# Performance work log

Measured on AMD Instinct MI355X. Metric: run time of the kernel, lower is better.

Reference implementation:

```python
import jax, jax.numpy as jnp
from jax import lax

D_MODEL = 1024
BATCH = 16
SEQ = 4096
DEPTH = 1
DEC_BATCH = 32
DEC_SEQ = 64
PAST_LEN = 2048

CHUNK = 64
D_HG = 512
HG_HEADS = 4
HG_DK = 128
HG_DV = 128
D_SW = 512
SW_HEADS = 8
SW_KV = 2
SW_GROUP = SW_HEADS // SW_KV
SW_HD = 64
WINDOW = 128
N_WIN = WINDOW // CHUNK
D_FF = 2816
D_IN = 4 * D_HG + (SW_HEADS + 2 * SW_KV) * SW_HD
N_MOD = 9
EPS = 1e-6


def rmsnorm(x, g):
    xf = x.astype(jnp.float32)
    y = xf * lax.rsqrt(jnp.mean(xf * xf, axis=-1, keepdims=True) + EPS)
    return (y * g.astype(jnp.float32)).astype(x.dtype)


def adaln(c, w, b):
    m = jax.nn.silu(c) @ w + b
    return jnp.split(m[:, None, :], N_MOD, axis=-1)


def modulate(x, g, shift, scale):
    return rmsnorm(x, g) * (1.0 + scale) + shift


def swiglu(h, w_up, w_down):
    gate, up = jnp.split(h @ w_up, 2, axis=-1)
    return (jax.nn.silu(gate) * up) @ w_down


def hgrn_lower_bound(lb_logits, layer):
    p = jax.nn.softmax(lb_logits.astype(jnp.float32), axis=0)
    return jnp.cumsum(p, axis=0)[layer]


def alibi_slopes():
    return jnp.exp2(-8.0 * jnp.arange(1, SW_HEADS + 1, dtype=jnp.float32) / SW_HEADS)


def in_projection(h, w_in, lb):
    lead = h.shape[:-1]
    o1 = 4 * D_HG
    o2 = o1 + SW_HEADS * SW_HD
    o3 = o2 + SW_KV * SW_HD
    q, f, i, og, sq, sk, sv = jnp.split(h @ w_in, [D_HG, 2 * D_HG, 3 * D_HG, o1, o2, o3], axis=-1)
    forget = lb + (1.0 - lb) * jax.nn.sigmoid(f.astype(jnp.float32))
    heads = lambda t, d: t.reshape(*lead, -1, d)
    hq = heads(jax.nn.silu(q.astype(jnp.float32)), HG_DK)
    hk = heads(1.0 - forget, HG_DK)
    hg = heads(jnp.log(forget), HG_DK)
    hv = heads(i.astype(jnp.float32), HG_DV)
    return hq, hk, hv, hg, heads(og, HG_DV), heads(sq, SW_HD), heads(sk, SW_HD), heads(sv, SW_HD)


def hgrn_chunk(S, q, k, v, g):
    L = q.shape[2]
    b = jnp.cumsum(g, axis=2)
    inter = jnp.einsum('bhtk,bhkv->bhtv', q * jnp.exp(b), S)
    causal = jnp.tril(jnp.ones((L, L), dtype=bool))
    diff = b[:, :, :, None, :] - b[:, :, None, :, :]
    decay = jnp.exp(jnp.where(causal[:, :, None], diff, -jnp.inf))
    A = jnp.einsum('bhtk,bhsk,bhtsk->bhts', q, k, decay)
    o = inter + jnp.einsum('bhts,bhsv->bhtv', A, v)
    b_last = b[:, :, -1:, :]
    S_new = jnp.exp(b_last[:, :, 0, :])[..., None] * S + jnp.einsum('bhsk,bhsv->bhkv', k * jnp.exp(b_last - b), v)
    return S_new, o


def hgrn_prompt(q, k, v, g):
    B, S_len = q.shape[:2]
    nc = S_len // CHUNK
    blocks = lambda t: t.reshape(B, nc, CHUNK, HG_HEADS, t.shape[-1]).transpose(1, 0, 3, 2, 4)
    S0 = jnp.zeros((B, HG_HEADS, HG_DK, HG_DV), jnp.float32)
    S_fin, o = lax.scan(lambda S, inp: hgrn_chunk(S, *inp), S0, (blocks(q), blocks(k), blocks(v), blocks(g)))
    o = o.transpose(1, 0, 3, 2, 4).reshape(B, S_len, HG_HEADS, HG_DV)
    return o, S_fin


def hgrn_readout(o, og, g_norm):
    y = rmsnorm(o, g_norm) * jax.nn.silu(og.astype(jnp.float32))
    return y.reshape(*o.shape[:-2], D_HG)


def sink_attention(q, k, v, q_pos, k_pos, k_valid, sinks):
    B, N, Lq = q.shape[:3]
    qg = q.reshape(B, N, Lq, SW_KV, SW_GROUP, SW_HD)
    s = jnp.einsum('bnqhgd,bnshd->bnhgqs', qg, k).astype(jnp.float32) * (SW_HD ** -0.5)
    slopes = alibi_slopes().reshape(SW_KV, SW_GROUP)
    dist = jnp.abs(q_pos[:, :, None] - k_pos[:, None, :]).astype(jnp.float32)
    s = s - slopes[None, None, :, :, None, None] * dist[None, :, None, None, :, :]
    s = jnp.where(k_valid[None, :, None, None, None, :], s, -jnp.inf)
    sink = sinks.astype(jnp.float32).reshape(SW_KV, SW_GROUP)[None, None, :, :, None, None]
    m = jnp.maximum(jnp.max(s, axis=-1, keepdims=True), sink)
    p = jnp.exp(s - m)
    p = p / (jnp.sum(p, axis=-1, keepdims=True) + jnp.exp(sink - m))
    o = jnp.einsum('bnhgqs,bnshd->bnqhgd', p.astype(v.dtype), v)
    return o.reshape(B, N, Lq, SW_HEADS * SW_HD)


def band_blocks(t):
    B, S_len = t.shape[:2]
    nc = S_len // CHUNK
    tp = jnp.pad(t, ((0, 0), (WINDOW, 0), (0, 0), (0, 0))).reshape(B, nc + N_WIN, CHUNK, SW_KV, SW_HD)
    return jnp.concatenate([tp[:, j:j + nc] for j in range(N_WIN + 1)], axis=2)


def mixer_prompt(h, w_in, lb, g_hgrn, sinks, w_out):
    B, S_len, _ = h.shape
    nc = S_len // CHUNK
    hq, hk, hv, hg, og, sq, sk, sv = in_projection(h, w_in, lb)
    o_hg, S_fin = hgrn_prompt(hq, hk, hv, hg)
    y_hg = hgrn_readout(o_hg, og, g_hgrn)
    q_pos = jnp.arange(nc)[:, None] * CHUNK + jnp.arange(CHUNK)[None, :]
    k_pos = jnp.arange(nc)[:, None] * CHUNK - WINDOW + jnp.arange((N_WIN + 1) * CHUNK)[None, :]
    y_sw = sink_attention(sq.reshape(B, nc, CHUNK, SW_HEADS, SW_HD), band_blocks(sk), band_blocks(sv),
                          q_pos, k_pos, k_pos >= 0, sinks).reshape(B, S_len, D_SW)
    out = jnp.concatenate([y_hg.astype(h.dtype), y_sw.astype(h.dtype)], axis=-1) @ w_out
    return out, S_fin, sk[:, -WINDOW:], sv[:, -WINDOW:]


def mixer_sample(h, S0, k_cache, v_cache, w_in, lb, g_hgrn, sinks, w_out):
    B, L, _ = h.shape
    hq, hk, hv, hg, og, sq, sk, sv = in_projection(h, w_in, lb)
    tr = lambda t: t.transpose(0, 2, 1, 3)
    S_new, o = hgrn_chunk(S0.astype(jnp.float32), tr(hq), tr(hk), tr(hv), tr(hg))
    y_hg = hgrn_readout(tr(o), og, g_hgrn)
    n_cache = k_cache.shape[1]
    k_all = jnp.concatenate([k_cache.astype(sk.dtype), sk], axis=1)
    v_all = jnp.concatenate([v_cache.astype(sv.dtype), sv], axis=1)
    q_pos = (n_cache + jnp.arange(L))[None, :]
    k_pos = jnp.arange(n_cache + L)[None, :]
    y_sw = sink_attention(sq.reshape(B, 1, L, SW_HEADS, SW_HD), k_all[:, None], v_all[:, None],
                          q_pos, k_pos, k_pos >= 0, sinks).reshape(B, L, D_SW)
    out = jnp.concatenate([y_hg.astype(h.dtype), y_sw.astype(h.dtype)], axis=-1) @ w_out
    return out, S_new, k_all[:, -WINDOW:], v_all[:, -WINDOW:]


def block(x, c, mix, w_ada, b_ada, g_ffn1, w_up1, w_down1, g_mix, g_ffn2, w_up2, w_down2):
    sh1, sc1, gt1, sh2, sc2, gt2, sh3, sc3, gt3 = adaln(c, w_ada, b_ada)
    x = x + 0.5 * gt1 * swiglu(modulate(x, g_ffn1, sh1, sc1), w_up1, w_down1)
    m, S_new, k_new, v_new = mix(modulate(x, g_mix, sh2, sc2))
    x = x + gt2 * m
    x = x + 0.5 * gt3 * swiglu(modulate(x, g_ffn2, sh3, sc3), w_up2, w_down2)
    return x, S_new, k_new, v_new


def setup_inputs(seed: int = 0) -> dict:
    key = jax.random.key(seed)
    ks = jax.random.split(key, 24)
    nrm = lambda k, shape, s=1.0: jax.random.normal(k, shape, jnp.float32) * s
    n_win = min(WINDOW, PAST_LEN)
    return {
        'x_prompt': nrm(ks[0], (BATCH, SEQ, D_MODEL)),
        'x_sample': nrm(ks[1], (DEC_BATCH, DEC_SEQ, D_MODEL)),
        'state_hgrn': nrm(ks[2], (DEPTH, DEC_BATCH, HG_HEADS, HG_DK, HG_DV), 0.5),
        'cache_k': nrm(ks[3], (DEPTH, DEC_BATCH, n_win, SW_KV, SW_HD)),
        'cache_v': nrm(ks[4], (DEPTH, DEC_BATCH, n_win, SW_KV, SW_HD)),
        'c_prompt': nrm(ks[5], (BATCH, D_MODEL)),
        'c_sample': nrm(ks[6], (DEC_BATCH, D_MODEL)),
        'w_ada': nrm(ks[7], (DEPTH, D_MODEL, N_MOD * D_MODEL), D_MODEL ** -0.5),
        'b_ada': nrm(ks[8], (DEPTH, N_MOD * D_MODEL), 0.01),
        'g_ffn1': 1.0 + nrm(ks[9], (DEPTH, D_MODEL), 0.02),
        'w_up1': nrm(ks[10], (DEPTH, D_MODEL, 2 * D_FF), D_MODEL ** -0.5),
        'w_down1': nrm(ks[11], (DEPTH, D_FF, D_MODEL), D_FF ** -0.5),
        'g_mix': 1.0 + nrm(ks[12], (DEPTH, D_MODEL), 0.02),
        'w_in': nrm(ks[13], (DEPTH, D_MODEL, D_IN), D_MODEL ** -0.5),
        'lb_logits': nrm(ks[14], (DEPTH + 1, D_HG), 0.1),
        'g_hgrn': 1.0 + nrm(ks[15], (DEPTH, HG_DV), 0.02),
        'sinks': nrm(ks[16], (DEPTH, SW_HEADS), 0.5),
        'w_out': nrm(ks[17], (DEPTH, D_MODEL, D_MODEL), D_MODEL ** -0.5),
        'g_ffn2': 1.0 + nrm(ks[18], (DEPTH, D_MODEL), 0.02),
        'w_up2': nrm(ks[19], (DEPTH, D_MODEL, 2 * D_FF), D_MODEL ** -0.5),
        'w_down2': nrm(ks[20], (DEPTH, D_FF, D_MODEL), D_FF ** -0.5),
        'g_final': 1.0 + nrm(ks[21], (D_MODEL,), 0.02),
    }


def reference(x_prompt, x_sample, state_hgrn, cache_k, cache_v, c_prompt, c_sample,
              w_ada, b_ada, g_ffn1, w_up1, w_down1, g_mix, w_in, lb_logits, g_hgrn, sinks,
              w_out, g_ffn2, w_up2, w_down2, g_final):
    xp, xs = x_prompt, x_sample
    sp_list, kp_list, vp_list, ss_list, ks_list, vs_list = [], [], [], [], [], []
    for l in range(DEPTH):
        lb = hgrn_lower_bound(lb_logits, l)
        ffn = (w_ada[l], b_ada[l], g_ffn1[l], w_up1[l], w_down1[l], g_mix[l], g_ffn2[l], w_up2[l], w_down2[l])
        mix_p = lambda h: mixer_prompt(h, w_in[l], lb, g_hgrn[l], sinks[l], w_out[l])
        mix_s = lambda h: mixer_sample(h, state_hgrn[l], cache_k[l], cache_v[l], w_in[l], lb, g_hgrn[l], sinks[l], w_out[l])
        xp, sp, kp, vp = block(xp, c_prompt, mix_p, *ffn)
        xs, ss, kss, vss = block(xs, c_sample, mix_s, *ffn)
        sp_list.append(sp); kp_list.append(kp); vp_list.append(vp)
        ss_list.append(ss); ks_list.append(kss); vs_list.append(vss)
    y_prompt = rmsnorm(xp, g_final)
    y_sample = rmsnorm(xs, g_final)
    new_state_hgrn_prompt = jnp.stack(sp_list)
    new_cache_k_prompt = jnp.stack(kp_list)
    new_cache_v_prompt = jnp.stack(vp_list)
    new_state_hgrn_sample = jnp.stack(ss_list)
    new_cache_k_sample = jnp.stack(ks_list)
    new_cache_v_sample = jnp.stack(vs_list)
    return (y_prompt, y_sample, new_state_hgrn_prompt, new_cache_k_prompt, new_cache_v_prompt, new_state_hgrn_sample, new_cache_k_sample, new_cache_v_sample)
```

## Files before the change

### kernel.hip

```cpp
#include <hip/hip_runtime.h>
#include <hip/hip_cooperative_groups.h>
#include <cstdio>
namespace cg = cooperative_groups;

#ifndef MK_LAUNCHES
#define MK_LAUNCHES 1
#endif

#define LAS __attribute__((address_space(3)))
typedef unsigned short bf16_t;
typedef short bf16x8 __attribute__((ext_vector_type(8)));
typedef float f32x4 __attribute__((ext_vector_type(4)));
typedef unsigned u32x4 __attribute__((ext_vector_type(4)));
typedef unsigned u32x2 __attribute__((ext_vector_type(2)));

constexpr int TP = 65536, TS = 2048, T = TP + TS, DM = 1024, DFF = 2816, DIN = 2816, NB = 48, NMOD = 9216;
constexpr int LDS_BYTES = 131072 + 8192;
constexpr int NPHASE = 13;

constexpr size_t O_Y = 0, O_STP = (size_t)T * DM, O_CKP = O_STP + 16 * 4 * 16384, O_CVP = O_CKP + 16 * 16384, O_STS = O_CVP + 16 * 16384,
                 O_CKS = O_STS + 32 * 4 * 16384, O_CVS = O_CKS + 32 * 16384;
constexpr size_t W_UP1 = 0, W_DN1 = W_UP1 + (size_t)2 * DFF * DM * 2, W_IN = W_DN1 + (size_t)DM * DFF * 2, W_OUT = W_IN + (size_t)DIN * DM * 2,
                 W_UP2 = W_OUT + (size_t)DM * DM * 2, W_DN2 = W_UP2 + (size_t)2 * DFF * DM * 2, W_MOD = W_DN2 + (size_t)DM * DFF * 2,
                 W_ZERO = W_MOD + (size_t)NB * NMOD * 4, W_H = W_ZERO + 65536, W_BIG = W_H + (size_t)T * DM * 2;
constexpr size_t Z_Q = 0, Z_K = Z_Q + (size_t)T * 512 * 2, Z_V = Z_K + (size_t)T * 512 * 2, Z_OG = Z_V + (size_t)T * 512 * 2, Z_SQ = Z_OG + (size_t)T * 512 * 2,
                 Z_G = Z_SQ + (size_t)T * 512 * 2, Z_SK = Z_G + (size_t)T * 512 * 4, Z_SV = Z_SK + (size_t)T * 128 * 2, Z_END = Z_SV + (size_t)T * 128 * 2;
constexpr size_t W_SSEG = W_BIG + Z_END, W_DSEG = W_SSEG + (size_t)64 * 4 * 16384 * 4, WS_NEED = W_DSEG + (size_t)64 * 4 * 128 * 4;

struct Params {
    const float *x_p, *x_s, *state, *cache_k, *cache_v, *c_p, *c_s, *w_ada, *b_ada, *g_ffn1, *w_up1, *w_down1, *g_mix, *w_in, *lb_logits, *g_hgrn, *sinks, *w_out,
        *g_ffn2, *w_up2, *w_down2, *g_final;
    float* out;
    unsigned char* ws;
    int ph_lo, ph_hi;
};

typedef float f32x2 __attribute__((ext_vector_type(2)));
typedef __bf16 bf16x2_t __attribute__((ext_vector_type(2)));
__device__ __forceinline__ unsigned cvt_pk_bf16(float lo, float hi) { const f32x2 v = {lo, hi}; return __builtin_bit_cast(unsigned, __builtin_convertvector(v, bf16x2_t)); }
__device__ __forceinline__ float bf_lo(unsigned w) { return __uint_as_float(w << 16); }
__device__ __forceinline__ float bf_hi(unsigned w) { return __uint_as_float(w & 0xffff0000u); }
__device__ __forceinline__ float bf2f(bf16_t b) { return __uint_as_float(((unsigned)b) << 16); }
__device__ __forceinline__ float fsilu(float v) { return v * __builtin_amdgcn_rcpf(1.0f + __expf(-v)); }
__device__ __forceinline__ int batch_of_row(int row) { return row < TP ? (row >> 12) : 16 + ((row - TP) >> 6); }

namespace pg8 {
constexpr int BM = 256, BK = 64, HALF = 128, HTB = HALF * BK * 2, STAGE_BYTES = 8 * HTB, NXCD = 8, WGM = 8;
__device__ __forceinline__ int lds_byte(int r, int c) { const int st = (r >> 4) * 2 + (c >> 5), rr = r & 15, cc = c & 31, ob = rr * 64 + cc * 2; return st * 1024 + (ob ^ (((ob >> 9) & 1) << 5)); }
__device__ __forceinline__ void stage_rc(int b, int& R, int& C) { const int st = b / 1024, sb = b % 1024, swz = sb ^ (((sb >> 9) & 1) << 5); R = (st >> 1) * 16 + swz / 64; C = (st & 1) * 32 + (swz % 64) / 2; }
__device__ __forceinline__ int perm32(int rho) { const int n = rho >> 4, i = rho & 15; return 8 * (i >> 2) + 4 * n + (i & 3); }
struct Unit { int pm, pn; };
struct Gemm { const bf16_t* A; const bf16_t* Bt; int M, N, K; };
struct StaticOrder {
    int nM, nN, nwg, G, c;
    __device__ void init(int M, int N, int G_, int c_) { nM = M / BM; nN = N / BM; nwg = nM * nN; G = G_; c = c_; }
    __device__ bool next(int i, Unit& u) const {
        const long L = (long)i * G + c; if (L >= nwg) return false;
        int wgid = (int)L; { const int q = nwg / NXCD, r = nwg % NXCD, xcd = wgid % NXCD, off = wgid / NXCD; wgid = (xcd < r ? xcd * (q + 1) : r * (q + 1) + (xcd - r) * q) + off; }
        const int nig = WGM * nN, gid = wgid / nig, fm = gid * WGM, gsz = (nM - fm) < WGM ? (nM - fm) : WGM;
        u.pm = fm + ((wgid % nig) % gsz); u.pn = (wgid % nig) / gsz; return true;
    }
};

template <class Epi>
__device__ __forceinline__ void gemm_phase(LAS unsigned char* lds, const Gemm g, const StaticOrder& S, const Epi& E) {
    const int tid = threadIdx.x, wid = __builtin_amdgcn_readfirstlane(tid >> 6), lane = tid & 63, wr = wid >> 2, wc = wid & 3, fr = lane & 15, fq = lane >> 4;
    const int K = g.K, nt = K / BK;
    unsigned voffA[2], voffB[2];
#pragma unroll
    for (int i = 0; i < 2; ++i) { int R, C; stage_rc(tid * 16 + i * 8192, R, C); const int Rb = Epi::PERM ? ((R & ~31) + perm32(R & 31)) : R;
        voffA[i] = (unsigned)(R * K + C) * 2u; voffB[i] = (unsigned)(Rb * K + C) * 2u; }
    const size_t kstep = (size_t)(BK * 2);
    const size_t hstep = (size_t)HALF * K * 2;
    const size_t tstep = 2 * hstep;
    const unsigned ldsw = (unsigned)wid * 1024u;
    const int aoff = lds_byte(wr * 64 + fr, fq * 8), boff = lds_byte(wc * 32 + fr, fq * 8);
#define PG8_SA(b, h) (((b) * 2 + (h)) * HTB)
#define PG8_SB(b, h) ((4 + (b) * 2 + (h)) * HTB)
#define PG8_STAGE(bufoff, gbase, voff) do { _Pragma("unroll") for (int _i = 0; _i < 2; ++_i) \
        __builtin_amdgcn_global_load_lds((const unsigned*)((const char*)(gbase) + (voff)[_i]), (LAS unsigned*)(lds + (bufoff) + ldsw + _i * 8192), 16, 0, 0); } while (0)
// ... 29 lines not shown
        for (int t = 0; t < nt; t += 2) {
            const bool last = (t == nt - 2);
            const char* a1 = cA + (size_t)(t + 1) * kstep;
            const char* a2 = last ? nA : cA + (size_t)(t + 2) * kstep; const char* b2 = last ? nB : cB + (size_t)(t + 2) * kstep;
            const char* a3 = a2 + kstep; const char* b3 = b2 + kstep;
            PG8_LDB(B0, 0, 0); PG8_SCHED; PG8_LDA(At, 0, 0); PG8_STAGE(PG8_SA(1, 1), a1 + hstep, voffA);
            PG8_WAIT_L(8); PG8_BAR; PG8_WAIT_L(0); PG8_MMA(0, 0, At, B0); PG8_BAR; PG8_SCHED;
            PG8_LDB(B1, 0, 1); PG8_STAGE(PG8_SB(0, 0), b2, voffB);
            PG8_BAR; PG8_WAIT_L(0); PG8_MMA(0, 1, At, B1); PG8_BAR;
            PG8_LDA(At, 0, 1); PG8_STAGE(PG8_SA(0, 0), a2, voffA);
            PG8_BAR; PG8_WAIT_L(0); PG8_MMA(1, 0, At, B0); PG8_BAR; PG8_SCHED;
            PG8_STAGE(PG8_SB(0, 1), b2 + hstep, voffB);
            PG8_WAIT_V(6); PG8_BAR; PG8_MMA(1, 1, At, B1); PG8_BAR;
            PG8_LDB(B0, 1, 0); PG8_SCHED; PG8_LDA(At, 1, 0); PG8_STAGE(PG8_SA(0, 1), a2 + hstep, voffA);
            PG8_WAIT_L(8); PG8_BAR; PG8_WAIT_L(0); PG8_MMA(0, 0, At, B0); PG8_BAR; PG8_SCHED;
            PG8_LDB(B1, 1, 1); PG8_STAGE(PG8_SB(1, 0), b3, voffB);
            PG8_BAR; PG8_WAIT_L(0); PG8_MMA(0, 1, At, B1); PG8_BAR;
            PG8_LDA(At, 1, 1); PG8_STAGE(PG8_SA(1, 0), a3, voffA);
            PG8_BAR; PG8_WAIT_L(0); PG8_MMA(1, 0, At, B0); PG8_BAR; PG8_SCHED;
            PG8_STAGE(PG8_SB(1, 1), b3 + hstep, voffB);
            PG8_WAIT_V(6); PG8_BAR; PG8_MMA(1, 1, At, B1); PG8_BAR;
        }
        E(acc, cur, wr, wc, fr, fq);
        if (!has_next) break;
#pragma unroll
        for (int a = 0; a < 2; ++a)
#pragma unroll
            for (int b = 0; b < 2; ++b)
#pragma unroll
                for (int m = 0; m < 4; ++m)
#pragma unroll
                    for (int n = 0; n < 2; ++n) acc[a][b][m][n] = (f32x4){0.f, 0.f, 0.f, 0.f};
        cur = nxt; cA = nA; cB = nB; ++ui;
    }
    PG8_WAIT_V(0);
    if (wr == 0) PG8_BAR;
    PG8_BAR;
#undef PG8_SA
#undef PG8_SB
#undef PG8_STAGE
#undef PG8_LDA
#undef PG8_LDB
#undef PG8_MMA
#undef PG8_WAIT_V
#undef PG8_WAIT_L
#undef PG8_BAR
#undef PG8_SCHED
}
}
using pg8::Unit;

struct EpiSwiglu {
    static constexpr bool PERM = true;
    bf16_t* H;
    __device__ __forceinline__ void operator()(const f32x4 (&acc)[2][2][4][2], const Unit& u, int wr, int wc, int fr, int fq) const {
        const int row0 = u.pm * 256 + wr * 64 + fr, col0 = u.pn * 128 + wc * 32 + 8 * fq;
#pragma unroll
        for (int ai = 0; ai < 2; ++ai)
#pragma unroll
            for (int m = 0; m < 4; ++m) {
                bf16_t* rowp = H + (size_t)(row0 + ai * 128 + m * 16) * DFF + col0;
                float v[8];
#pragma unroll
                for (int n = 0; n < 2; ++n)
#pragma unroll
                    for (int j = 0; j < 4; ++j) v[n * 4 + j] = fsilu(acc[ai][0][m][n][j]) * acc[ai][1][m][n][j];
                u32x4 w; w.x = cvt_pk_bf16(v[0], v[1]); w.y = cvt_pk_bf16(v[2], v[3]); w.z = cvt_pk_bf16(v[4], v[5]); w.w = cvt_pk_bf16(v[6], v[7]);
                *(u32x4*)rowp = w;
            }
    }
};
struct EpiResid {
    static constexpr bool PERM = false;
    const float* xa; const float* xb; float* out; const float* gate; float coef;
    __device__ __forceinline__ void operator()(const f32x4 (&acc)[2][2][4][2], const Unit& u, int wr, int wc, int fr, int fq) const {
        const int col0 = u.pn * 256 + wc * 32 + 4 * fq;
#pragma unroll
        for (int ai = 0; ai < 2; ++ai) {
            const int b = u.pm < 256 ? (u.pm >> 4) : 16 + (u.pm - 256) * 4 + ai * 2 + wr;
            const float* gp = gate + (size_t)b * NMOD + col0;
            f32x4 gv[2][2];
#pragma unroll
            for (int bj = 0; bj < 2; ++bj)
#pragma unroll
                for (int n = 0; n < 2; ++n) gv[bj][n] = *(const f32x4*)(gp + bj * 128 + n * 16) * coef;
#pragma unroll
            for (int m = 0; m < 4; ++m) {
                const int row = u.pm * 256 + ai * 128 + wr * 64 + m * 16 + fr;
                const float* bp = (row < TP ? xa + (size_t)row * DM : xb + (size_t)(row - TP) * DM) + col0;
                float* op = out + (size_t)row * DM + col0;
#pragma unroll
                for (int bj = 0; bj < 2; ++bj)
#pragma unroll
                    for (int n = 0; n < 2; ++n) { const f32x4 x = *(const f32x4*)(bp + bj * 128 + n * 16); *(f32x4*)(op + bj * 128 + n * 16) = x + gv[bj][n] * acc[ai][bj][m][n]; }
            }
        }
    }
};
struct EpiInproj {
    static constexpr bool PERM = true;
    unsigned char* big; const float* lbl; float* out;
    __device__ __forceinline__ void store8(bf16_t* p, const f32x4& a, const f32x4& b) const {
        u32x4 w; w.x = cvt_pk_bf16(a[0], a[1]); w.y = cvt_pk_bf16(a[2], a[3]); w.z = cvt_pk_bf16(b[0], b[1]); w.w = cvt_pk_bf16(b[2], b[3]); *(u32x4*)p = w;
    }
    __device__ __forceinline__ void operator()(const f32x4 (&acc)[2][2][4][2], const Unit& u, int wr, int wc, int fr, int fq) const {
        const int row0 = u.pm * 256 + wr * 64 + fr, cw = wc * 32 + 8 * fq;
        const int pn = u.pn;
        if (pn == 2 || pn == 3) {
            bf16_t* zk = (bf16_t*)(big + Z_K); float* zg = (float*)(big + Z_G);
#pragma unroll
            for (int bj = 0; bj < 2; ++bj) {
                const int cc = (pn - 2) * 256 + bj * 128 + cw;
                float lb[8];
#pragma unroll
                for (int j = 0; j < 8; ++j) lb[j] = 1.0f / (1.0f + expf(lbl[512 + cc + j] - lbl[cc + j]));
#pragma unroll
                for (int ai = 0; ai < 2; ++ai)
#pragma unroll
                    for (int m = 0; m < 4; ++m) {
                        const size_t row = (size_t)(row0 + ai * 128 + m * 16);
                        f32x4 kk[2], gg[2];
#pragma unroll
                        for (int n = 0; n < 2; ++n)
#pragma unroll
                            for (int j = 0; j < 4; ++j) {
                                const float f = acc[ai][bj][m][n][j], l = lb[n * 4 + j];
                                const float e = __expf(-f), sg = 1.0f / (1.0f + e);
                                const float forget = l + (1.0f - l) * sg;
                                kk[n][j] = (1.0f - l) * (1.0f - sg);
                                gg[n][j] = logf(forget);
                            }
                        store8(zk + row * 512 + cc, kk[0], kk[1]);
                        *(f32x4*)(zg + row * 512 + cc) = gg[0]; *(f32x4*)(zg + row * 512 + cc + 4) = gg[1];
                    }
            }
        } else if (pn == 10) {
#pragma unroll
            for (int bj = 0; bj < 2; ++bj) {
                bf16_t* z = (bf16_t*)(big + (bj ? Z_SV : Z_SK));
#pragma unroll
                for (int ai = 0; ai < 2; ++ai) {
                    float* cp = nullptr;
                    if (u.pm < 256) { if ((u.pm & 15) == 15 && ai == 1) cp = out + (bj ? O_CVP : O_CKP) + (size_t)(u.pm >> 4) * 16384 + (size_t)(wr * 64) * 128; }
                    else cp = out + (bj ? O_CVS : O_CKS) + (size_t)((u.pm - 256) * 4 + ai * 2 + wr) * 16384 + (size_t)64 * 128;
#pragma unroll
                    for (int m = 0; m < 4; ++m) {
                        const size_t row = (size_t)(row0 + ai * 128 + m * 16);
                        store8(z + row * 128 + cw, acc[ai][bj][m][0], acc[ai][bj][m][1]);
                        if (cp) { float* q = cp + (size_t)(m * 16 + fr) * 128 + cw; *(f32x4*)q = acc[ai][bj][m][0]; *(f32x4*)(q + 4) = acc[ai][bj][m][1]; }
                    }
                }
            }
        } else {
            const bool isq = pn < 2 || pn == 6 || pn == 7;
            const size_t zoff = pn < 2 ? Z_Q : (pn < 6 ? Z_V : (pn < 8 ? Z_OG : Z_SQ));
            const int cbase = (pn & 1) * 256;
            bf16_t* z = (bf16_t*)(big + zoff);
#pragma unroll
            for (int bj = 0; bj < 2; ++bj)
#pragma unroll
                for (int ai = 0; ai < 2; ++ai)
#pragma unroll
                    for (int m = 0; m < 4; ++m) {
                        const size_t row = (size_t)(row0 + ai * 128 + m * 16);
                        f32x4 a = acc[ai][bj][m][0], b = acc[ai][bj][m][1];
                        if (isq) {
#pragma unroll
                            for (int j = 0; j < 4; ++j) { a[j] = fsilu(a[j]); b[j] = fsilu(b[j]); }
                        }
                        store8(z + row * 512 + cbase + bj * 128 + cw, a, b);
                    }
        }
    }
};

__device__ __forceinline__ void cvt_tile(const float* src, bf16_t* dst, int K, int N, int mode, int tile, LAS float* tl) {
    const int tid = threadIdx.x;
    const int ntn = N >> 6, tk = tile / ntn, tn = tile - tk * ntn, k0 = tk * 64, n0 = tn * 64;
#pragma unroll
    for (int i = 0; i < 2; ++i) {
        const int r = (tid >> 4) + 32 * i, c4 = (tid & 15) * 4;
        const f32x4 v = *(const f32x4*)(src + (size_t)(k0 + r) * N + n0 + c4);
        tl[r * 65 + c4 + 0] = v[0]; tl[r * 65 + c4 + 1] = v[1]; tl[r * 65 + c4 + 2] = v[2]; tl[r * 65 + c4 + 3] = v[3];
// ... 10 lines not shown
    __syncthreads();
}

__device__ __forceinline__ void adaln_strip(const Params& p, int strip, LAS unsigned char* lds) {
    LAS float* sc = (LAS float*)lds;
    const int tid = threadIdx.x, col = tid & 63, kg = tid >> 6;
    float acc[NB];
#pragma unroll
    for (int b = 0; b < NB; ++b) acc[b] = 0.f;
    for (int ch = 0; ch < 4; ++ch) {
        __syncthreads();
        for (int e = tid; e < NB * 256; e += 512) {
            const int b = e >> 8, kk = e & 255;
            const float c = b < 16 ? p.c_p[b * DM + ch * 256 + kk] : p.c_s[(b - 16) * DM + ch * 256 + kk];
            sc[kk * NB + b] = c / (1.0f + expf(-c));
        }
        __syncthreads();
        for (int kk = 0; kk < 32; ++kk) {
            const int kl = kg * 32 + kk, k = ch * 256 + kl;
            const float w = p.w_ada[(size_t)k * NMOD + strip * 64 + col];
            const LAS f32x4* s4 = (const LAS f32x4*)(sc + kl * NB);
#pragma unroll
            for (int b4 = 0; b4 < NB / 4; ++b4) { const f32x4 s = s4[b4]; acc[4 * b4] += s[0] * w; acc[4 * b4 + 1] += s[1] * w; acc[4 * b4 + 2] += s[2] * w; acc[4 * b4 + 3] += s[3] * w; }
        }
    }
    __syncthreads();
    LAS float* red = (LAS float*)lds;
#pragma unroll
    for (int b = 0; b < NB; ++b) red[(kg * NB + b) * 64 + col] = acc[b];
    __syncthreads();
    float* mod = (float*)(p.ws + W_MOD);
    for (int e = tid; e < NB * 64; e += 512) {
        const int b = e >> 6, c = e & 63;
        float s = 0.f;
#pragma unroll
        for (int g = 0; g < 8; ++g) s += red[(g * NB + b) * 64 + c];
        mod[(size_t)b * NMOD + strip * 64 + c] = s + p.b_ada[strip * 64 + c];
    }
    __syncthreads();
}

__device__ __forceinline__ void phase0(const Params& p, LAS unsigned char* lds) {
    if (blockIdx.x < 144) adaln_strip(p, blockIdx.x, lds);
    {
        const size_t n4 = (size_t)32 * 64 * 128 / 4;
        for (size_t i = (size_t)blockIdx.x * 512 + threadIdx.x; i < 2 * n4; i += (size_t)gridDim.x * 512) {
            const int which = i >= n4; const size_t j = which ? i - n4 : i;
            const size_t sb = j / 2048, r = j % 2048;
            const f32x4 v = *(const f32x4*)((which ? p.cache_v : p.cache_k) + sb * 16384 + 8192 + r * 4);
            *(f32x4*)(p.out + (which ? O_CVS : O_CKS) + sb * 16384 + r * 4) = v;
        }
    }
    for (int i = blockIdx.x * 512 + threadIdx.x; i < 16384; i += gridDim.x * 512) ((float*)(p.ws + W_ZERO))[i] = 0.f;
    LAS float* tl = (LAS float*)lds;
    for (int t = blockIdx.x; t < 5184; t += gridDim.x) {
        if (t < 1408) cvt_tile(p.w_up1, (bf16_t*)(p.ws + W_UP1), DM, 2 * DFF, 1, t, tl);
        else if (t < 2112) cvt_tile(p.w_down1, (bf16_t*)(p.ws + W_DN1), DFF, DM, 0, t - 1408, tl);
        else if (t < 2816) cvt_tile(p.w_in, (bf16_t*)(p.ws + W_IN), DM, DIN, 0, t - 2112, tl);
        else if (t < 3072) cvt_tile(p.w_out, (bf16_t*)(p.ws + W_OUT), DM, DM, 0, t - 2816, tl);
        else if (t < 4480) cvt_tile(p.w_up2, (bf16_t*)(p.ws + W_UP2), DM, 2 * DFF, 1, t - 3072, tl);
        else cvt_tile(p.w_down2, (bf16_t*)(p.ws + W_DN2), DFF, DM, 0, t - 4480, tl);
    }
}

__device__ __forceinline__ float wave_sum(float v) {
#pragma unroll
    for (int o = 32; o > 0; o >>= 1) v += __shfl_xor(v, o);
    return v;
}
__device__ __forceinline__ void norm_mod_row(const f32x4 (&v)[4], const float* gvec, const float* mrow, int shift_idx, int scale_idx, bf16_t* hrow, int lane) {
    float ss = 0.f;
#pragma unroll
    for (int i = 0; i < 4; ++i) ss += v[i][0] * v[i][0] + v[i][1] * v[i][1] + v[i][2] * v[i][2] + v[i][3] * v[i][3];
    ss = wave_sum(ss);
    const float rstd = rsqrtf(ss * (1.0f / DM) + 1e-6f);
#pragma unroll
    for (int i = 0; i < 2; ++i) {
        const int c0 = i * 512 + lane * 8;
        float y[8];
#pragma unroll
        for (int q = 0; q < 2; ++q) {
            const f32x4 g = *(const f32x4*)(gvec + c0 + 4 * q), sc = *(const f32x4*)(mrow + scale_idx * DM + c0 + 4 * q), sh = *(const f32x4*)(mrow + shift_idx * DM + c0 + 4 * q);
#pragma unroll
            for (int j = 0; j < 4; ++j) y[4 * q + j] = v[2 * i + q][j] * rstd * g[j] * (1.0f + sc[j]) + sh[j];
        }
        u32x4 w; w.x = cvt_pk_bf16(y[0], y[1]); w.y = cvt_pk_bf16(y[2], y[3]); w.z = cvt_pk_bf16(y[4], y[5]); w.w = cvt_pk_bf16(y[6], y[7]);
        *(u32x4*)(hrow + c0) = w;
    }
}
__device__ __forceinline__ void norm_mod_phase(const float* xa, const float* xb, const float* gvec, const float* mod, int shift_idx, int scale_idx, bf16_t* h) {
    const int wid = threadIdx.x >> 6, lane = threadIdx.x & 63, stride = gridDim.x * 8;
    for (int row = blockIdx.x * 8 + wid; row < T; row += 2 * stride) {
        const int row2 = row + stride; const bool has2 = row2 < T; const int r2 = has2 ? row2 : row;
        const float* s1 = row < TP ? xa + (size_t)row * DM : xb + (size_t)(row - TP) * DM;
        const float* s2 = r2 < TP ? xa + (size_t)r2 * DM : xb + (size_t)(r2 - TP) * DM;
        f32x4 v1[4], v2[4];
#pragma unroll
        for (int i = 0; i < 2; ++i) { v1[2 * i] = *(const f32x4*)(s1 + i * 512 + lane * 8); v1[2 * i + 1] = *(const f32x4*)(s1 + i * 512 + lane * 8 + 4); }
#pragma unroll
        for (int i = 0; i < 2; ++i) { v2[2 * i] = *(const f32x4*)(s2 + i * 512 + lane * 8); v2[2 * i + 1] = *(const f32x4*)(s2 + i * 512 + lane * 8 + 4); }
        norm_mod_row(v1, gvec, mod + (size_t)batch_of_row(row) * NMOD, shift_idx, scale_idx, h + (size_t)row * DM, lane);
        if (has2) norm_mod_row(v2, gvec, mod + (size_t)batch_of_row(r2) * NMOD, shift_idx, scale_idx, h + (size_t)r2 * DM, lane);
    }
}
__device__ __forceinline__ void final_norm_phase(float* x, const float* gvec) {
    const int wid = threadIdx.x >> 6, lane = threadIdx.x & 63, stride = gridDim.x * 8;
// ... 329 lines not shown
        l += __shfl_xor(l, 16); l += __shfl_xor(l, 32);
        l += __expf(sink - mx);
        const float rl = 1.0f / l;
        f32x4 o[4];
#pragma unroll
        for (int dt = 0; dt < 4; ++dt) o[dt] = (f32x4){0.f, 0.f, 0.f, 0.f};
#pragma unroll
        for (int k6 = 0; k6 < 6; ++k6) {
            if (k6 >= 2 * jb0) {
                union { u32x4 u; bf16x8 b; } pf;
                pf.u = (u32x4){cvt_pk_bf16(sc[2 * k6][0], sc[2 * k6][1]), cvt_pk_bf16(sc[2 * k6][2], sc[2 * k6][3]), cvt_pk_bf16(sc[2 * k6 + 1][0], sc[2 * k6 + 1][1]), cvt_pk_bf16(sc[2 * k6 + 1][2], sc[2 * k6 + 1][3])};
#pragma unroll
                for (int dt = 0; dt < 4; ++dt) {
                    union { u32x4 u; bf16x8 b; } vf;
                    const u32x2 lo = *(const LAS u32x2*)(Vt + (16 * dt + fr) * 200 + 32 * k6 + 4 * fq), hi = *(const LAS u32x2*)(Vt + (16 * dt + fr) * 200 + 32 * k6 + 16 + 4 * fq);
                    vf.u = (u32x4){lo.x, lo.y, hi.x, hi.y};
                    o[dt] = mfma16(vf.b, pf.b, o[dt]);
                }
            }
        }
#pragma unroll
        for (int dt = 0; dt < 4; ++dt) {
            u32x2 w; w.x = cvt_pk_bf16(o[dt][0] * rl, o[dt][1] * rl); w.y = cvt_pk_bf16(o[dt][2] * rl, o[dt][3] * rl);
            *(u32x2*)(ymix + (row0 + t) * DM + 512 + hh * 64 + 16 * dt + 4 * fq) = w;
        }
    }
}

__device__ __forceinline__ void mixer_phase_a(const Params& p, LAS unsigned char* lds) {
    for (int u = blockIdx.x; u < 256; u += gridDim.x) {
        const int bh = u >> 2, seg = u & 3, b = bh >> 2, h = bh & 3;
        hgrn_unit(p, b * 4096 + seg * 1024, 16, h, (const float*)(p.ws + W_ZERO), (float*)(p.ws + W_SSEG) + (size_t)u * 16384, seg ? 1 : 0,
                  (float*)(p.ws + W_DSEG) + (size_t)u * 128, lds);
    }
}
__device__ __forceinline__ void mixer_phase_b(const Params& p, LAS unsigned char* lds) {
    for (int it = blockIdx.x; it < 192 + 2112 + 128; it += gridDim.x) {
        if (it < 192) hgrn_fix_unit(p, it / 3, 1 + it % 3, lds);
        else if (it < 192 + 2112) attn_unit(p, it - 192, lds);
        else { const int su = it - 192 - 2112, sb = su >> 2, h = su & 3; hgrn_unit(p, TP + sb * 64, 1, h, p.state + (size_t)su * 16384, p.out + O_STS + (size_t)su * 16384, 0, nullptr, lds); }
    }
}

__global__ void __launch_bounds__(512, 2) mk_fwd(Params p) {
    extern __shared__ __attribute__((aligned(16))) unsigned char lds_raw[];
    LAS unsigned char* lds = (LAS unsigned char*)lds_raw;
    cg::grid_group grid = cg::this_grid();
    float* mod = (float*)(p.ws + W_MOD);
    bf16_t* hbuf = (bf16_t*)(p.ws + W_H);
    bf16_t* hidden = (bf16_t*)(p.ws + W_BIG);
    float* xres = p.out + O_Y;
    pg8::StaticOrder so;
#ifndef PH_MASK
#define PH_MASK 0x1FFF
#endif
#define PHASE_BEGIN(i) if (((PH_MASK >> (i)) & 1) && p.ph_lo <= (i) && (i) < p.ph_hi) { if ((i) > p.ph_lo) grid.sync();
#define PHASE_END }
    PHASE_BEGIN(0) phase0(p, lds); PHASE_END
    PHASE_BEGIN(1) norm_mod_phase(p.x_p, p.x_s, p.g_ffn1, mod, 0, 1, hbuf); PHASE_END
    PHASE_BEGIN(2) { so.init(T, 2 * DFF, gridDim.x, blockIdx.x); pg8::Gemm g{hbuf, (const bf16_t*)(p.ws + W_UP1), T, 2 * DFF, DM}; EpiSwiglu e{hidden}; pg8::gemm_phase(lds, g, so, e); } PHASE_END
    PHASE_BEGIN(3) { so.init(T, DM, gridDim.x, blockIdx.x); pg8::Gemm g{hidden, (const bf16_t*)(p.ws + W_DN1), T, DM, DFF}; EpiResid e{p.x_p, p.x_s, xres, mod + 2 * DM, 0.5f}; pg8::gemm_phase(lds, g, so, e); } PHASE_END
    PHASE_BEGIN(4) norm_mod_phase(xres, xres + (size_t)TP * DM, p.g_mix, mod, 3, 4, hbuf); PHASE_END
    PHASE_BEGIN(5) { so.init(T, DIN, gridDim.x, blockIdx.x); pg8::Gemm g{hbuf, (const bf16_t*)(p.ws + W_IN), T, DIN, DM}; EpiInproj e{p.ws + W_BIG, p.lb_logits, p.out}; pg8::gemm_phase(lds, g, so, e); } PHASE_END
    PHASE_BEGIN(6) mixer_phase_a(p, lds); PHASE_END
    PHASE_BEGIN(7) mixer_phase_b(p, lds); PHASE_END
    PHASE_BEGIN(8) { so.init(T, DM, gridDim.x, blockIdx.x); pg8::Gemm g{hbuf, (const bf16_t*)(p.ws + W_OUT), T, DM, DM}; EpiResid e{xres, xres + (size_t)TP * DM, xres, mod + 5 * DM, 1.0f}; pg8::gemm_phase(lds, g, so, e); } PHASE_END
    PHASE_BEGIN(9) norm_mod_phase(xres, xres + (size_t)TP * DM, p.g_ffn2, mod, 6, 7, hbuf); PHASE_END
    PHASE_BEGIN(10) { so.init(T, 2 * DFF, gridDim.x, blockIdx.x); pg8::Gemm g{hbuf, (const bf16_t*)(p.ws + W_UP2), T, 2 * DFF, DM}; EpiSwiglu e{hidden}; pg8::gemm_phase(lds, g, so, e); } PHASE_END
    PHASE_BEGIN(11) { so.init(T, DM, gridDim.x, blockIdx.x); pg8::Gemm g{hidden, (const bf16_t*)(p.ws + W_DN2), T, DM, DFF}; EpiResid e{xres, xres + (size_t)TP * DM, xres, mod + 8 * DM, 0.5f}; pg8::gemm_phase(lds, g, so, e); } PHASE_END
    PHASE_BEGIN(12) final_norm_phase(xres, p.g_final); PHASE_END
}

extern "C" void kernel_launch(void* const* d_in, const int* in_sizes, int n_in, void* d_out, int out_size, void* d_ws, size_t ws_size, hipStream_t stream) {
    static int grid_blocks = 0;
    if (!grid_blocks) {
        int dev = 0, cus = 0, per_cu = 0;
        hipGetDevice(&dev);
        hipDeviceGetAttribute(&cus, hipDeviceAttributeMultiprocessorCount, dev);
        hipFuncSetAttribute((const void*)mk_fwd, hipFuncAttributeMaxDynamicSharedMemorySize, LDS_BYTES);
        hipOccupancyMaxActiveBlocksPerMultiprocessor(&per_cu, (const void*)mk_fwd, 512, LDS_BYTES);
        if (per_cu < 1) per_cu = 1;
        grid_blocks = cus * per_cu;
        if (grid_blocks > 256) grid_blocks = 256;
        if (ws_size < WS_NEED) fprintf(stderr, "kernel_launch: workspace too small: %zu < %zu\n", ws_size, (size_t)WS_NEED);
    }
    Params p{};
    const float** pp = (const float**)&p;
    for (int i = 0; i < 22; ++i) pp[i] = (const float*)d_in[i];
    p.out = (float*)d_out; p.ws = (unsigned char*)d_ws;
#if MK_LAUNCHES == 1
    p.ph_lo = 0; p.ph_hi = NPHASE;
    void* args[] = {&p};
    hipError_t e = hipLaunchCooperativeKernel((const void*)mk_fwd, dim3(grid_blocks), dim3(512), args, LDS_BYTES, stream);
    if (e != hipSuccess) fprintf(stderr, "cooperative launch failed: %s (grid %d)\n", hipGetErrorString(e), grid_blocks);
#else
    for (int i = 0; i < NPHASE; ++i) { p.ph_lo = i; p.ph_hi = i + 1; hipLaunchKernelGGL(mk_fwd, dim3(grid_blocks), dim3(512), LDS_BYTES, stream, p); }
#endif
}
```

Baseline: 4.035 ms.

## Fold RMSNorm+adaLN modulation into residual epilogues and following GEMM epilogues

Drops the two standalone norm_mod phases (and their grid syncs). The residual GEMM epilogues now write the unnormalized, scale-modulated activation in bf16 and accumulate per-row sum of squares with atomics. The next GEMM's epilogue applies the rsqrt row factor and adds a precomputed per-batch shift projection (shift @ W, computed as small extra GEMMs in phase 2). It also switches a few epilogue transcendentals to fast intrinsics. This trades two full activation read/write passes for atomics, extra small GEMMs and slightly different rounding, since the norm is applied after the bf16 matmul.

```diff
diff --git a/kernel.hip b/kernel.hip
--- a/kernel.hip
+++ b/kernel.hip
@@ -16,7 +16,7 @@
 
 constexpr int TP = 65536, TS = 2048, T = TP + TS, DM = 1024, DFF = 2816, DIN = 2816, NB = 48, NMOD = 9216;
 constexpr int LDS_BYTES = 131072 + 8192;
-constexpr int NPHASE = 13;
+constexpr int NPHASE = 11;
 
 constexpr size_t O_Y = 0, O_STP = (size_t)T * DM, O_CKP = O_STP + 16 * 4 * 16384, O_CVP = O_CKP + 16 * 16384, O_STS = O_CVP + 16 * 16384,
                  O_CKS = O_STS + 32 * 4 * 16384, O_CVS = O_CKS + 32 * 16384;
@@ -25,7 +25,8 @@
                  W_ZERO = W_MOD + (size_t)NB * NMOD * 4, W_H = W_ZERO + 65536, W_BIG = W_H + (size_t)T * DM * 2;
 constexpr size_t Z_Q = 0, Z_K = Z_Q + (size_t)T * 512 * 2, Z_V = Z_K + (size_t)T * 512 * 2, Z_OG = Z_V + (size_t)T * 512 * 2, Z_SQ = Z_OG + (size_t)T * 512 * 2,
                  Z_G = Z_SQ + (size_t)T * 512 * 2, Z_SK = Z_G + (size_t)T * 512 * 4, Z_SV = Z_SK + (size_t)T * 128 * 2, Z_END = Z_SV + (size_t)T * 128 * 2;
-constexpr size_t W_SSEG = W_BIG + Z_END, W_DSEG = W_SSEG + (size_t)64 * 4 * 16384 * 4, WS_NEED = W_DSEG + (size_t)64 * 4 * 128 * 4;
+constexpr size_t W_SSEG = W_BIG + Z_END, W_DSEG = W_SSEG + (size_t)64 * 4 * 16384 * 4, W_HB2 = W_DSEG + (size_t)64 * 4 * 128 * 4, W_SSQ = W_HB2 + (size_t)T * DM * 2  , W_SHWI = W_SSQ + (size_t)2 * T * 4  ,
+                 W_SHWU = W_SHWI + (size_t)256 * DIN * 4  , W_ASH = W_SHWU + (size_t)256 * 2 * DFF * 4  , WS_NEED = W_ASH + (size_t)2 * 256 * DM * 2;
 
 struct Params {
     const float *x_p, *x_s, *state, *cache_k, *cache_v, *c_p, *c_s, *w_ada, *b_ada, *g_ffn1, *w_up1, *w_down1, *g_mix, *w_in, *lb_logits, *g_hgrn, *sinks, *w_out,
@@ -161,60 +162,138 @@
 
 struct EpiSwiglu {
     static constexpr bool PERM = true;
-    bf16_t* H;
+    bf16_t* H; const float* ssq; const float* shw;
     __device__ __forceinline__ void operator()(const f32x4 (&acc)[2][2][4][2], const Unit& u, int wr, int wc, int fr, int fq) const {
         const int row0 = u.pm * 256 + wr * 64 + fr, col0 = u.pn * 128 + wc * 32 + 8 * fq;
 #pragma unroll
-        for (int ai = 0; ai < 2; ++ai)
+        for (int ai = 0; ai < 2; ++ai) {
+            f32x4 sg[2], su[2];
+            if (ssq) {
+                const int b = u.pm < 256 ? (u.pm >> 4) : 16 + (u.pm - 256) * 4 + ai * 2 + wr;
+                const float* sp = shw + (size_t)b * (2 * DFF) + u.pn * 256 + wc * 32 + 8 * fq;
+                sg[0] = *(const f32x4*)sp; sg[1] = *(const f32x4*)(sp + 4); su[0] = *(const f32x4*)(sp + 128); su[1] = *(const f32x4*)(sp + 132);
+            }
 #pragma unroll
             for (int m = 0; m < 4; ++m) {
-                bf16_t* rowp = H + (size_t)(row0 + ai * 128 + m * 16) * DFF + col0;
+                const int row = row0 + ai * 128 + m * 16;
+                bf16_t* rowp = H + (size_t)row * DFF + col0;
+                const float r = ssq ? rsqrtf(ssq[row] * (1.0f / DM) + 1e-6f) : 1.0f;
                 float v[8];
 #pragma unroll
                 for (int n = 0; n < 2; ++n)
 #pragma unroll
-                    for (int j = 0; j < 4; ++j) v[n * 4 + j] = fsilu(acc[ai][0][m][n][j]) * acc[ai][1][m][n][j];
+                    for (int j = 0; j < 4; ++j) {
+                        float g = acc[ai][0][m][n][j], uu = acc[ai][1][m][n][j];
+                        if (ssq) { g = g * r + sg[n][j]; uu = uu * r + su[n][j]; }
+                        v[n * 4 + j] = fsilu(g) * uu;
+                    }
                 u32x4 w; w.x = cvt_pk_bf16(v[0], v[1]); w.y = cvt_pk_bf16(v[2], v[3]); w.z = cvt_pk_bf16(v[4], v[5]); w.w = cvt_pk_bf16(v[6], v[7]);
                 *(u32x4*)rowp = w;
+            }
+        }
+    }
+};
+struct EpiPlainF32 {
+    static constexpr bool PERM = false;
+    float* C; int ldc;
+    __device__ __forceinline__ void operator()(const f32x4 (&acc)[2][2][4][2], const Unit& u, int wr, int wc, int fr, int fq) const {
+        const int col0 = u.pn * 256 + wc * 32 + 4 * fq;
+#pragma unroll
+        for (int ai = 0; ai < 2; ++ai)
+#pragma unroll
+            for (int m = 0; m < 4; ++m) {
+                float* op = C + (size_t)(u.pm * 256 + ai * 128 + wr * 64 + m * 16 + fr) * ldc + col0;
+#pragma unroll
+                for (int bj = 0; bj < 2; ++bj)
+#pragma unroll
+                    for (int n = 0; n < 2; ++n) *(f32x4*)(op + bj * 128 + n * 16) = acc[ai][bj][m][n];
             }
     }
 };
 struct EpiResid {
     static constexpr bool PERM = false;
-    const float* xa; const float* xb; float* out; const float* gate; float coef;
+    const float* xa; const float* xb; float* out; const float* gate;
+    bf16_t* an; const float* gn; const float* scn; float* ssq;
+    float coef; int pad_;
     __device__ __forceinline__ void operator()(const f32x4 (&acc)[2][2][4][2], const Unit& u, int wr, int wc, int fr, int fq) const {
         const int col0 = u.pn * 256 + wc * 32 + 4 * fq;
+        const float* const xa = this->xa; const float* const xb = this->xb; float* const out = this->out; const float* const gate = this->gate; const float coef = this->coef;
+        bf16_t* const an = this->an; const float* const gn = this->gn; const float* const scn = this->scn; float* const ssq = this->ssq;
 #pragma unroll
         for (int ai = 0; ai < 2; ++ai) {
             const int b = u.pm < 256 ? (u.pm >> 4) : 16 + (u.pm - 256) * 4 + ai * 2 + wr;
             const float* gp = gate + (size_t)b * NMOD + col0;
-            f32x4 gv[2][2];
+            f32x4 gv[2][2], gs[2][2];
 #pragma unroll
             for (int bj = 0; bj < 2; ++bj)
 #pragma unroll
-                for (int n = 0; n < 2; ++n) gv[bj][n] = *(const f32x4*)(gp + bj * 128 + n * 16) * coef;
-#pragma unroll
-            for (int m = 0; m < 4; ++m) {
-                const int row = u.pm * 256 + ai * 128 + wr * 64 + m * 16 + fr;
-                const float* bp = (row < TP ? xa + (size_t)row * DM : xb + (size_t)(row - TP) * DM) + col0;
-                float* op = out + (size_t)row * DM + col0;
-#pragma unroll
-                for (int bj = 0; bj < 2; ++bj)
-#pragma unroll
-                    for (int n = 0; n < 2; ++n) { const f32x4 x = *(const f32x4*)(bp + bj * 128 + n * 16); *(f32x4*)(op + bj * 128 + n * 16) = x + gv[bj][n] * acc[ai][bj][m][n]; }
+                for (int n = 0; n < 2; ++n) {
+                    gv[bj][n] = *(const f32x4*)(gp + bj * 128 + n * 16) * coef;
+                    if (an) gs[bj][n] = *(const f32x4*)(gn + col0 + bj * 128 + n * 16) * (*(const f32x4*)(scn + (size_t)b * NMOD + col0 + bj * 128 + n * 16) + 1.0f);
+                }
+#pragma unroll
+            for (int mh = 0; mh < 2; ++mh) {
+                f32x4 xv[2][2][2];
+#pragma unroll
+                for (int mi = 0; mi < 2; ++mi) {
+                    const int row = u.pm * 256 + ai * 128 + wr * 64 + (2 * mh + mi) * 16 + fr;
+                    const float* bp = (row < TP ? xa + (size_t)row * DM : xb + (size_t)(row - TP) * DM) + col0;
+#pragma unroll
+                    for (int bj = 0; bj < 2; ++bj)
+#pragma unroll
+                        for (int n = 0; n < 2; ++n) xv[mi][bj][n] = *(const f32x4*)(bp + bj * 128 + n * 16);
+                }
+#pragma unroll
+                for (int mi = 0; mi < 2; ++mi) {
+                    const int m = 2 * mh + mi;
+                    const int row = u.pm * 256 + ai * 128 + wr * 64 + m * 16 + fr;
+                    float* op = out + (size_t)row * DM + col0;
+                    float sq = 0.f;
+#pragma unroll
+                    for (int bj = 0; bj < 2; ++bj)
+#pragma unroll
+                        for (int n = 0; n < 2; ++n) {
+                            const f32x4 x = xv[mi][bj][n] + gv[bj][n] * acc[ai][bj][m][n];
+                            *(f32x4*)(op + bj * 128 + n * 16) = x;
+                            if (an) {
+                                sq += x[0] * x[0] + x[1] * x[1] + x[2] * x[2] + x[3] * x[3];
+                                const f32x4 y = x * gs[bj][n];
+                                u32x2 w; w.x = cvt_pk_bf16(y[0], y[1]); w.y = cvt_pk_bf16(y[2], y[3]);
+                                *(u32x2*)(an + (size_t)row * DM + col0 + bj * 128 + n * 16) = w;
+                            }
+                        }
+                    if (an) { sq += __shfl_xor(sq, 16); sq += __shfl_xor(sq, 32); if (fq == 0) __hip_atomic_fetch_add(ssq + row, sq, __ATOMIC_RELAXED, __HIP_MEMORY_SCOPE_AGENT); }
+                }
             }
         }
     }
 };
 struct EpiInproj {
     static constexpr bool PERM = true;
-    unsigned char* big; const float* lbl; float* out;
+    unsigned char* big; const float* lbl; float* out; const float* ssq; const float* shw;
     __device__ __forceinline__ void store8(bf16_t* p, const f32x4& a, const f32x4& b) const {
         u32x4 w; w.x = cvt_pk_bf16(a[0], a[1]); w.y = cvt_pk_bf16(a[2], a[3]); w.z = cvt_pk_bf16(b[0], b[1]); w.w = cvt_pk_bf16(b[2], b[3]); *(u32x4*)p = w;
     }
-    __device__ __forceinline__ void operator()(const f32x4 (&acc)[2][2][4][2], const Unit& u, int wr, int wc, int fr, int fq) const {
+    __device__ __forceinline__ void operator()(const f32x4 (&acc_)[2][2][4][2], const Unit& u, int wr, int wc, int fr, int fq) const {
         const int row0 = u.pm * 256 + wr * 64 + fr, cw = wc * 32 + 8 * fq;
         const int pn = u.pn;
+        f32x4 acc[2][2][4][2];
+#pragma unroll
+        for (int ai = 0; ai < 2; ++ai) {
+            const int b = u.pm < 256 ? (u.pm >> 4) : 16 + (u.pm - 256) * 4 + ai * 2 + wr;
+            const float* sp = shw + (size_t)b * DIN + pn * 256 + cw;
+            f32x4 sh[2][2];
+#pragma unroll
+            for (int bj = 0; bj < 2; ++bj) { sh[bj][0] = *(const f32x4*)(sp + bj * 128); sh[bj][1] = *(const f32x4*)(sp + bj * 128 + 4); }
+#pragma unroll
+            for (int m = 0; m < 4; ++m) {
+                const float r = rsqrtf(ssq[row0 + ai * 128 + m * 16] * (1.0f / DM) + 1e-6f);
+#pragma unroll
+                for (int bj = 0; bj < 2; ++bj)
+#pragma unroll
+                    for (int n = 0; n < 2; ++n) acc[ai][bj][m][n] = acc_[ai][bj][m][n] * r + sh[bj][n];
+            }
+        }
         if (pn == 2 || pn == 3) {
             bf16_t* zk = (bf16_t*)(big + Z_K); float* zg = (float*)(big + Z_G);
 #pragma unroll
@@ -222,7 +301,7 @@
                 const int cc = (pn - 2) * 256 + bj * 128 + cw;
                 float lb[8];
 #pragma unroll
-                for (int j = 0; j < 8; ++j) lb[j] = 1.0f / (1.0f + expf(lbl[512 + cc + j] - lbl[cc + j]));
+                for (int j = 0; j < 8; ++j) lb[j] = 1.0f / (1.0f + __expf(lbl[512 + cc + j] - lbl[cc + j]));
 #pragma unroll
                 for (int ai = 0; ai < 2; ++ai)
 #pragma unroll
@@ -234,10 +313,10 @@
 #pragma unroll
                             for (int j = 0; j < 4; ++j) {
                                 const float f = acc[ai][bj][m][n][j], l = lb[n * 4 + j];
-                                const float e = __expf(-f), sg = 1.0f / (1.0f + e);
+                                const float e = __expf(-f), sg = __builtin_amdgcn_rcpf(1.0f + e);
                                 const float forget = l + (1.0f - l) * sg;
                                 kk[n][j] = (1.0f - l) * (1.0f - sg);
-                                gg[n][j] = logf(forget);
+                                gg[n][j] = __logf(forget);
                             }
                         store8(zk + row * 512 + cc, kk[0], kk[1]);
                         *(f32x4*)(zg + row * 512 + cc) = gg[0]; *(f32x4*)(zg + row * 512 + cc + 4) = gg[1];
@@ -354,6 +433,7 @@
         }
     }
     for (int i = blockIdx.x * 512 + threadIdx.x; i < 16384; i += gridDim.x * 512) ((float*)(p.ws + W_ZERO))[i] = 0.f;
+    for (int i = blockIdx.x * 512 + threadIdx.x; i < 2 * T; i += gridDim.x * 512) ((float*)(p.ws + W_SSQ))[i] = 0.f;
     LAS float* tl = (LAS float*)lds;
     for (int t = blockIdx.x; t < 5184; t += gridDim.x) {
         if (t < 1408) cvt_tile(p.w_up1, (bf16_t*)(p.ws + W_UP1), DM, 2 * DFF, 1, t, tl);
@@ -789,23 +869,35 @@
     float* xres = p.out + O_Y;
     pg8::StaticOrder so;
 #ifndef PH_MASK
-#define PH_MASK 0x1FFF
+#define PH_MASK 0x7FF
 #endif
 #define PHASE_BEGIN(i) if (((PH_MASK >> (i)) & 1) && p.ph_lo <= (i) && (i) < p.ph_hi) { if ((i) > p.ph_lo) grid.sync();
 #define PHASE_END }
+    bf16_t* hb2 = (bf16_t*)(p.ws + W_HB2);
+    float* ssq2 = (float*)(p.ws + W_SSQ); float* ssq3 = ssq2 + T;
+    float* shwi = (float*)(p.ws + W_SHWI); float* shwu = (float*)(p.ws + W_SHWU);
+    bf16_t* ash = (bf16_t*)(p.ws + W_ASH);
     PHASE_BEGIN(0) phase0(p, lds); PHASE_END
-    PHASE_BEGIN(1) norm_mod_phase(p.x_p, p.x_s, p.g_ffn1, mod, 0, 1, hbuf); PHASE_END
-    PHASE_BEGIN(2) { so.init(T, 2 * DFF, gridDim.x, blockIdx.x); pg8::Gemm g{hbuf, (const bf16_t*)(p.ws + W_UP1), T, 2 * DFF, DM}; EpiSwiglu e{hidden}; pg8::gemm_phase(lds, g, so, e); } PHASE_END
-    PHASE_BEGIN(3) { so.init(T, DM, gridDim.x, blockIdx.x); pg8::Gemm g{hidden, (const bf16_t*)(p.ws + W_DN1), T, DM, DFF}; EpiResid e{p.x_p, p.x_s, xres, mod + 2 * DM, 0.5f}; pg8::gemm_phase(lds, g, so, e); } PHASE_END
-    PHASE_BEGIN(4) norm_mod_phase(xres, xres + (size_t)TP * DM, p.g_mix, mod, 3, 4, hbuf); PHASE_END
-    PHASE_BEGIN(5) { so.init(T, DIN, gridDim.x, blockIdx.x); pg8::Gemm g{hbuf, (const bf16_t*)(p.ws + W_IN), T, DIN, DM}; EpiInproj e{p.ws + W_BIG, p.lb_logits, p.out}; pg8::gemm_phase(lds, g, so, e); } PHASE_END
-    PHASE_BEGIN(6) mixer_phase_a(p, lds); PHASE_END
-    PHASE_BEGIN(7) mixer_phase_b(p, lds); PHASE_END
-    PHASE_BEGIN(8) { so.init(T, DM, gridDim.x, blockIdx.x); pg8::Gemm g{hbuf, (const bf16_t*)(p.ws + W_OUT), T, DM, DM}; EpiResid e{xres, xres + (size_t)TP * DM, xres, mod + 5 * DM, 1.0f}; pg8::gemm_phase(lds, g, so, e); } PHASE_END
-    PHASE_BEGIN(9) norm_mod_phase(xres, xres + (size_t)TP * DM, p.g_ffn2, mod, 6, 7, hbuf); PHASE_END
-    PHASE_BEGIN(10) { so.init(T, 2 * DFF, gridDim.x, blockIdx.x); pg8::Gemm g{hbuf, (const bf16_t*)(p.ws + W_UP2), T, 2 * DFF, DM}; EpiSwiglu e{hidden}; pg8::gemm_phase(lds, g, so, e); } PHASE_END
-    PHASE_BEGIN(11) { so.init(T, DM, gridDim.x, blockIdx.x); pg8::Gemm g{hidden, (const bf16_t*)(p.ws + W_DN2), T, DM, DFF}; EpiResid e{xres, xres + (size_t)TP * DM, xres, mod + 8 * DM, 0.5f}; pg8::gemm_phase(lds, g, so, e); } PHASE_END
-    PHASE_BEGIN(12) final_norm_phase(xres, p.g_final); PHASE_END
+    PHASE_BEGIN(1) {
+        norm_mod_phase(p.x_p, p.x_s, p.g_ffn1, mod, 0, 1, hbuf);
+        for (int i = blockIdx.x * 512 + threadIdx.x; i < 2 * 256 * DM; i += gridDim.x * 512) {
+            const int w = i / (256 * DM), r = (i / DM) & 255, k = i & (DM - 1);
+            ash[i] = r < NB ? (bf16_t)(cvt_pk_bf16(mod[(size_t)r * NMOD + (w ? 6 : 3) * DM + k], 0.f) & 0xffffu) : (bf16_t)0;
+        }
+    } PHASE_END
+    PHASE_BEGIN(2) {
+        { so.init(T, 2 * DFF, gridDim.x, blockIdx.x); pg8::Gemm g{hbuf, (const bf16_t*)(p.ws + W_UP1), T, 2 * DFF, DM}; EpiSwiglu e{hidden, nullptr, nullptr}; pg8::gemm_phase(lds, g, so, e); }
+        { so.init(256, DIN, gridDim.x, (blockIdx.x + 80) & 255); pg8::Gemm g{ash, (const bf16_t*)(p.ws + W_IN), 256, DIN, DM}; EpiPlainF32 e{shwi, DIN}; pg8::gemm_phase(lds, g, so, e); }
+        { so.init(256, 2 * DFF, gridDim.x, (blockIdx.x + 69) & 255); pg8::Gemm g{ash + 256 * DM, (const bf16_t*)(p.ws + W_UP2), 256, 2 * DFF, DM}; EpiPlainF32 e{shwu, 2 * DFF}; pg8::gemm_phase(lds, g, so, e); }
+    } PHASE_END
+    PHASE_BEGIN(3) { so.init(T, DM, gridDim.x, blockIdx.x); pg8::Gemm g{hidden, (const bf16_t*)(p.ws + W_DN1), T, DM, DFF}; EpiResid e{p.x_p, p.x_s, xres, mod + 2 * DM, hbuf, p.g_mix, mod + 4 * DM, ssq2, 0.5f, 0}; pg8::gemm_phase(lds, g, so, e); } PHASE_END
+    PHASE_BEGIN(4) { so.init(T, DIN, gridDim.x, blockIdx.x); pg8::Gemm g{hbuf, (const bf16_t*)(p.ws + W_IN), T, DIN, DM}; EpiInproj e{p.ws + W_BIG, p.lb_logits, p.out, ssq2, shwi}; pg8::gemm_phase(lds, g, so, e); } PHASE_END
+    PHASE_BEGIN(5) mixer_phase_a(p, lds); PHASE_END
+    PHASE_BEGIN(6) mixer_phase_b(p, lds); PHASE_END
+    PHASE_BEGIN(7) { so.init(T, DM, gridDim.x, blockIdx.x); pg8::Gemm g{hbuf, (const bf16_t*)(p.ws + W_OUT), T, DM, DM}; EpiResid e{xres, xres + (size_t)TP * DM, xres, mod + 5 * DM, hb2, p.g_ffn2, mod + 7 * DM, ssq3, 1.0f, 0}; pg8::gemm_phase(lds, g, so, e); } PHASE_END
+    PHASE_BEGIN(8) { so.init(T, 2 * DFF, gridDim.x, blockIdx.x); pg8::Gemm g{hb2, (const bf16_t*)(p.ws + W_UP2), T, 2 * DFF, DM}; EpiSwiglu e{hidden, ssq3, shwu}; pg8::gemm_phase(lds, g, so, e); } PHASE_END
+    PHASE_BEGIN(9) { so.init(T, DM, gridDim.x, blockIdx.x); pg8::Gemm g{hidden, (const bf16_t*)(p.ws + W_DN2), T, DM, DFF}; EpiResid e{xres, xres + (size_t)TP * DM, xres, mod + 8 * DM, nullptr, nullptr, nullptr, nullptr, 0.5f, 0}; pg8::gemm_phase(lds, g, so, e); } PHASE_END
+    PHASE_BEGIN(10) final_norm_phase(xres, p.g_final); PHASE_END
 }
 
 extern "C" void kernel_launch(void* const* d_in, const int* in_sizes, int n_in, void* d_out, int out_size, void* d_ws, size_t ws_size, hipStream_t stream) {
```

Result: faster. 3.940 ms (-2.4%).
